# Kernel tuning notes

Hardware: AMD Instinct MI355X
Metric: run time of the kernel (lower is better)

## Reference

```python
import math, functools
import jax, jax.numpy as jnp
from jax import lax

D_MODEL = 2048
BATCH = 8
SEQ = 2048
DEPTH = 4

GRID_W = 64
CTX_LEN = 256
Q_BLOCK = 128
ROPE_BASE = 10000.0
NORM_EPS = 1e-6
N_MIXERS = 3

DA_HEAD_DIM = 64
DA_HEADS = D_MODEL // (2 * DA_HEAD_DIM)
DA_V_DIM = 2 * DA_HEAD_DIM

GQ_HEAD_DIM = 128
GQ_HEADS = D_MODEL // GQ_HEAD_DIM
GQ_KV_HEADS = GQ_HEADS // 4
GQ_Q_W = GQ_HEADS * GQ_HEAD_DIM
GQ_KV_W = GQ_KV_HEADS * GQ_HEAD_DIM

ML_NOPE_DIM = 128
ML_ROPE_DIM = 64
ML_V_DIM = 128
ML_HEADS = D_MODEL // ML_V_DIM
ML_Q_RANK = D_MODEL // 4
ML_KV_RANK = D_MODEL // 4


def rmsnorm(x, g):
    xf = x.astype(jnp.float32)
    y = xf * lax.rsqrt(jnp.mean(xf * xf, axis=-1, keepdims=True) + NORM_EPS)
    return (y * g.astype(jnp.float32)).astype(x.dtype)


def rope_1d(x, pos):
    half = x.shape[-1] // 2
    inv_freq = ROPE_BASE ** (-jnp.arange(half, dtype=jnp.float32) / half)
    ang = pos[:, None] * inv_freq[None, :]
    cos = jnp.cos(ang)[None, :, None, :]
    sin = jnp.sin(ang)[None, :, None, :]
    xf = x.astype(jnp.float32)
    x1, x2 = xf[..., :half], xf[..., half:]
    return jnp.concatenate([x1 * cos - x2 * sin, x1 * sin + x2 * cos], axis=-1).astype(x.dtype)


def rope_2d(x, rows, cols):
    d = x.shape[-1] // 2
    return jnp.concatenate([rope_1d(x[..., :d], rows), rope_1d(x[..., d:], cols)], axis=-1)


def grid_positions(n_tokens):
    n_rows = n_tokens // GRID_W
    rows = jnp.repeat(jnp.arange(n_rows, dtype=jnp.float32), GRID_W)
    cols = jnp.tile(jnp.arange(GRID_W, dtype=jnp.float32), n_rows)
    return rows, cols


def sweep_query_blocks(fn, qs):
    b, s = qs[0].shape[:2]
    nb = s // Q_BLOCK
    blocks = tuple(jnp.swapaxes(q.reshape((b, nb, Q_BLOCK) + q.shape[2:]), 0, 1) for q in qs)
    out = lax.map(lambda blk: fn(*blk), blocks)
    out = jnp.swapaxes(out, 0, 1)
    return out.reshape((b, s) + out.shape[3:])


def lambda_init_fn(layer):
    return 0.8 - 0.6 * math.exp(-0.3 * layer)


def diff_attn_core(q, k, v, lam):
    s = jnp.einsum('bqhnd,bkhnd->bhnqk', q, k).astype(jnp.float32) * (DA_HEAD_DIM ** -0.5)
    p = jax.nn.softmax(s, axis=-1)
    a = p[:, :, 0] - lam * p[:, :, 1]
    return jnp.einsum('bhqk,bkhe->bqhe', a.astype(v.dtype), v)


def diff_attn_mixer(xl, xc, need_ctx, *, rows, cols, w_in, lam_q1, lam_k1, lam_q2, lam_k2, subln_g, w_out, lambda_init):
    f32 = jnp.float32
    lam = (jnp.exp(jnp.sum(lam_q1.astype(f32) * lam_k1.astype(f32)))
           - jnp.exp(jnp.sum(lam_q2.astype(f32) * lam_k2.astype(f32))) + lambda_init)

    def project(x, use_rope):
        b, s, _ = x.shape
        q, k, v, g = jnp.split(x @ w_in, 4, axis=-1)
        q = q.reshape(b, s, 2 * DA_HEADS, DA_HEAD_DIM)
        k = k.reshape(b, s, 2 * DA_HEADS, DA_HEAD_DIM)
        if use_rope:
            q = rope_2d(q, rows, cols)
            k = rope_2d(k, rows, cols)
        q = q.reshape(b, s, DA_HEADS, 2, DA_HEAD_DIM)
        k = k.reshape(b, s, DA_HEADS, 2, DA_HEAD_DIM)
        v = v.reshape(b, s, DA_HEADS, DA_V_DIM)
        return q, k, v, g

    def finish(o, g):
        o = rmsnorm(o, subln_g) * (1.0 - lambda_init)
        o = o.reshape(o.shape[:2] + (D_MODEL,)) * jax.nn.silu(g)
        return o @ w_out

    ql, kl, vl, gl = project(xl, True)
    qc, kc, vc, gc = project(xc, False)
    k_all = jnp.concatenate([kl, kc], axis=1)
    v_all = jnp.concatenate([vl, vc], axis=1)
    ol = sweep_query_blocks(lambda q: diff_attn_core(q, k_all, v_all, lam), (ql,))
    yl = finish(ol, gl)
    yc = finish(diff_attn_core(qc, kc, vc, lam), gc) if need_ctx else None
    return yl, yc


def gqa_core(q, k, v):
    s = jnp.einsum('bqgrd,bkgd->bgrqk', q, k).astype(jnp.float32) * (GQ_HEAD_DIM ** -0.5)
    p = jax.nn.softmax(s, axis=-1)
    return jnp.einsum('bgrqk,bkgd->bqgrd', p.astype(v.dtype), v)


def gqa_mixer(xl, xc, need_ctx, *, rows, cols, w_in, q_norm_g, k_norm_g, w_out):
    rep = GQ_HEADS // GQ_KV_HEADS

    def project(x, use_rope):
        b, s, _ = x.shape
        q, k, v, g = jnp.split(x @ w_in, [GQ_Q_W, GQ_Q_W + GQ_KV_W, GQ_Q_W + 2 * GQ_KV_W], axis=-1)
        q = rmsnorm(q.reshape(b, s, GQ_HEADS, GQ_HEAD_DIM), q_norm_g)
        k = rmsnorm(k.reshape(b, s, GQ_KV_HEADS, GQ_HEAD_DIM), k_norm_g)
        v = v.reshape(b, s, GQ_KV_HEADS, GQ_HEAD_DIM)
        if use_rope:
            q = rope_2d(q, rows, cols)
            k = rope_2d(k, rows, cols)
        q = q.reshape(b, s, GQ_KV_HEADS, rep, GQ_HEAD_DIM)
        return q, k, v, g

    def finish(o, g):
        o = o.reshape(o.shape[:2] + (D_MODEL,)) * jax.nn.silu(g)
        return o @ w_out

    ql, kl, vl, gl = project(xl, True)
    qc, kc, vc, gc = project(xc, False)
    k_all = jnp.concatenate([kl, kc], axis=1)
    v_all = jnp.concatenate([vl, vc], axis=1)
    ol = sweep_query_blocks(lambda q: gqa_core(q, k_all, v_all), (ql,))
    yl = finish(ol, gl)
    yc = finish(gqa_core(qc, kc, vc), gc) if need_ctx else None
    return yl, yc


def mla_core(q_n, q_r, k_n, k_r, v):
    s = (jnp.einsum('bqhd,bkhd->bhqk', q_n, k_n).astype(jnp.float32)
         + jnp.einsum('bqhd,bkd->bhqk', q_r, k_r).astype(jnp.float32))
    p = jax.nn.softmax(s * ((ML_NOPE_DIM + ML_ROPE_DIM) ** -0.5), axis=-1)
    return jnp.einsum('bhqk,bkhd->bqhd', p.astype(v.dtype), v)


def mla_mixer(xl, xc, need_ctx, *, rows, cols, w_in, q_a_norm_g, w_q_b, kv_a_norm_g, w_kv_b, w_out):
    def project(x, use_rope):
        b, s, _ = x.shape
        q_a, kv_a, k_r, g = jnp.split(
            x @ w_in, [ML_Q_RANK, ML_Q_RANK + ML_KV_RANK, ML_Q_RANK + ML_KV_RANK + ML_ROPE_DIM], axis=-1)
        q = (rmsnorm(q_a, q_a_norm_g) @ w_q_b).reshape(b, s, ML_HEADS, ML_NOPE_DIM + ML_ROPE_DIM)
        q_n, q_r = q[..., :ML_NOPE_DIM], q[..., ML_NOPE_DIM:]
        kv = (rmsnorm(kv_a, kv_a_norm_g) @ w_kv_b).reshape(b, s, ML_HEADS, ML_NOPE_DIM + ML_V_DIM)
        k_n, v = kv[..., :ML_NOPE_DIM], kv[..., ML_NOPE_DIM:]
        k_r = k_r[:, :, None, :]
        if use_rope:
            q_r = rope_2d(q_r, rows, cols)
            k_r = rope_2d(k_r, rows, cols)
        return q_n, q_r, k_n, k_r[:, :, 0, :], v, g

    def finish(o, g):
        o = o.reshape(o.shape[:2] + (ML_HEADS * ML_V_DIM,)) * jax.nn.silu(g)
        return o @ w_out

    qnl, qrl, knl, krl, vl, gl = project(xl, True)
    qnc, qrc, knc, krc, vc, gc = project(xc, False)
    kn_all = jnp.concatenate([knl, knc], axis=1)
    kr_all = jnp.concatenate([krl, krc], axis=1)
    v_all = jnp.concatenate([vl, vc], axis=1)
    ol = sweep_query_blocks(lambda qn, qr: mla_core(qn, qr, kn_all, kr_all, v_all), (qnl, qrl))
    yl = finish(ol, gl)
    yc = finish(mla_core(qnc, qrc, knc, krc, vc), gc) if need_ctx else None
    return yl, yc


def sandwich_layer(h_lat, h_ctx, c, c_ctx, ada_w, ada_b, pre_g, post_g, mixer_fn, need_ctx):
    shift, scale, gate = jnp.split(jax.nn.silu(c)[:, None, :] @ ada_w + ada_b, 3, axis=-1)
    shift_c, scale_c, gate_c = jnp.split(jax.nn.silu(c_ctx)[None, None, :] @ ada_w + ada_b, 3, axis=-1)
    xl = rmsnorm(h_lat, pre_g) * (1.0 + scale) + shift
    xc = rmsnorm(h_ctx, pre_g) * (1.0 + scale_c) + shift_c
    yl, yc = mixer_fn(xl, xc, need_ctx)
    h_lat = h_lat + gate * rmsnorm(yl, post_g)
    if need_ctx:
        h_ctx = h_ctx + gate_c * rmsnorm(yc, post_g)
    return h_lat, h_ctx


def setup_inputs(seed: int = 0) -> dict:
    key = jax.random.key(seed)
    keys = iter(jax.random.split(key, 64))
    f32 = jnp.float32

    def dense(fan_in, fan_out, gain=1.0):
        return jax.random.normal(next(keys), (fan_in, fan_out), f32) * (gain * fan_in ** -0.5)

    def norm_gain(n):
        return 1.0 + 0.02 * jax.random.normal(next(keys), (n,), f32)

    def small(n, s):
        return s * jax.random.normal(next(keys), (n,), f32)

    p = {
        'x': jax.random.normal(next(keys), (BATCH, SEQ, D_MODEL), f32),
        'c': jax.random.normal(next(keys), (BATCH, D_MODEL), f32),
        'ctx': jax.random.normal(next(keys), (BATCH, CTX_LEN, D_MODEL), f32),
        'c_ctx': jax.random.normal(next(keys), (D_MODEL,), f32),
    }
    for l in range(DEPTH):
        kind = l % N_MIXERS
        pre = 'l%d_' % l
        p[pre + 'ada_w'] = dense(D_MODEL, 3 * D_MODEL, 0.5)
        p[pre + 'ada_b'] = small(3 * D_MODEL, 0.01)
        p[pre + 'pre_g'] = norm_gain(D_MODEL)
        p[pre + 'post_g'] = norm_gain(D_MODEL)
        if kind == 0:
            p[pre + 'w_in'] = dense(D_MODEL, 4 * D_MODEL)
            for name in ('lam_q1', 'lam_k1', 'lam_q2', 'lam_k2'):
                p[pre + name] = small(DA_HEAD_DIM, 0.1)
            p[pre + 'subln_g'] = norm_gain(DA_V_DIM)
        elif kind == 1:
            p[pre + 'w_in'] = dense(D_MODEL, GQ_Q_W + 2 * GQ_KV_W + D_MODEL)
            p[pre + 'q_norm_g'] = norm_gain(GQ_HEAD_DIM)
            p[pre + 'k_norm_g'] = norm_gain(GQ_HEAD_DIM)
        else:
            p[pre + 'w_in'] = dense(D_MODEL, ML_Q_RANK + ML_KV_RANK + ML_ROPE_DIM + D_MODEL)
            p[pre + 'q_a_norm_g'] = norm_gain(ML_Q_RANK)
            p[pre + 'w_q_b'] = dense(ML_Q_RANK, ML_HEADS * (ML_NOPE_DIM + ML_ROPE_DIM))
            p[pre + 'kv_a_norm_g'] = norm_gain(ML_KV_RANK)
            p[pre + 'w_kv_b'] = dense(ML_KV_RANK, ML_HEADS * (ML_NOPE_DIM + ML_V_DIM))
        p[pre + 'w_out'] = dense(D_MODEL, D_MODEL)
    return p


def reference(x, c, ctx, c_ctx,
              l0_ada_w, l0_ada_b, l0_pre_g, l0_post_g, l0_w_in, l0_lam_q1, l0_lam_k1, l0_lam_q2, l0_lam_k2, l0_subln_g, l0_w_out,
              l1_ada_w, l1_ada_b, l1_pre_g, l1_post_g, l1_w_in, l1_q_norm_g, l1_k_norm_g, l1_w_out,
              l2_ada_w, l2_ada_b, l2_pre_g, l2_post_g, l2_w_in, l2_q_a_norm_g, l2_w_q_b, l2_kv_a_norm_g, l2_w_kv_b, l2_w_out,
              l3_ada_w, l3_ada_b, l3_pre_g, l3_post_g, l3_w_in, l3_lam_q1, l3_lam_k1, l3_lam_q2, l3_lam_k2, l3_subln_g, l3_w_out):
    rows, cols = grid_positions(x.shape[1])
    common = [
        (l0_ada_w, l0_ada_b, l0_pre_g, l0_post_g),
        (l1_ada_w, l1_ada_b, l1_pre_g, l1_post_g),
        (l2_ada_w, l2_ada_b, l2_pre_g, l2_post_g),
        (l3_ada_w, l3_ada_b, l3_pre_g, l3_post_g),
    ]
    mixers = [
        functools.partial(diff_attn_mixer, rows=rows, cols=cols, w_in=l0_w_in, lam_q1=l0_lam_q1, lam_k1=l0_lam_k1,
                          lam_q2=l0_lam_q2, lam_k2=l0_lam_k2, subln_g=l0_subln_g, w_out=l0_w_out,
                          lambda_init=lambda_init_fn(0)),
        functools.partial(gqa_mixer, rows=rows, cols=cols, w_in=l1_w_in, q_norm_g=l1_q_norm_g,
# ... rest of the reference not shown
```

## Files before the change

### kernel.hip

```cpp
#include <hip/hip_runtime.h>
#include <hip/hip_cooperative_groups.h>
#include <cstdio>
#include <cstdint>
namespace cg = cooperative_groups;
#ifndef GOUT_SPLIT
#define GOUT_SPLIT 0
#endif
__device__ __forceinline__ int otid() { int t = threadIdx.x; asm volatile("" : "+v"(t)); return t; }
namespace pg8 {
#define PG8_LAS __attribute__((address_space(3)))
typedef unsigned short bf16_t;
typedef short bf16x8 __attribute__((ext_vector_type(8)));
typedef float f32x4 __attribute__((ext_vector_type(4)));
typedef unsigned u32x4 __attribute__((ext_vector_type(4)));
constexpr int BM = 256, BK = 64, HALF = 128, HTB = HALF * BK * 2  , STAGE_BYTES = 8 * HTB, NXCD = 8, WGM = 8;

__host__ __device__ __forceinline__ int lds_byte(int r, int c) { const int st = (r >> 4) * 2 + (c >> 5), rr = r & 15, cc = c & 31, ob = rr * 64 + cc * 2; return st * 1024 + (ob ^ (((ob >> 9) & 1) << 5)); }
__host__ __device__ __forceinline__ void stage_rc(int b, int& R, int& C) { const int st = b / 1024, sb = b % 1024, swz = sb ^ (((sb >> 9) & 1) << 5); R = (st >> 1) * 16 + swz / 64; C = (st & 1) * 32 + (swz % 64) / 2; }
__host__ __device__ __forceinline__ int perm32(int rho) { const int n = rho >> 4, i = rho & 15; return 8 * (i >> 2) + 4 * n + (i & 3); }

struct Unit { int pm, pn; };
struct Gemm { const bf16_t* A; const bf16_t* Bt; int M, N, K, ld; };

struct StaticOrder {
    int nM, nN, nwg, G, c; bool skip9 = false; bool one = false; int opm = 0, opn = 0;
    __host__ __device__ void init(int M, int N, int G_, int c_) { nM = M / BM; nN = N / BM; nwg = nM * nN; G = G_; c = c_; }
    __host__ __device__ bool next(int i, Unit& u) const {
        if (one) { if (i > 0) return false; u.pm = opm; u.pn = opn; return true; }
        const long L = (long)i * G + c; if (L >= nwg) return false;
        int wgid = (int)L; { const int q = nwg / NXCD, r = nwg % NXCD, xcd = wgid % NXCD, off = wgid / NXCD; wgid = (xcd < r ? xcd * (q + 1) : r * (q + 1) + (xcd - r) * q) + off; }
        const int nig = WGM * nN, gid = wgid / nig, fm = gid * WGM, gsz = (nM - fm) < WGM ? (nM - fm) : WGM;
        u.pm = fm + ((wgid % nig) % gsz); u.pn = (wgid % nig) / gsz; if (skip9) u.pm += u.pm >> 3; return true;
    }
    __device__ __forceinline__ void a_ready(const Unit&) const {}
    __device__ __forceinline__ void done(const Unit&) const {}
};
__device__ __forceinline__ unsigned cvt_pk_bf16(float lo, float hi) { unsigned r; asm volatile("v_cvt_pk_bf16_f32 %0, %1, %2" : "=v"(r) : "v"(lo), "v"(hi)); return r; }
template <class Epi, class Sched, bool ALIGN_EPI = false, bool SP2 = false>
__device__ __forceinline__ void gemm_phase(PG8_LAS unsigned char* lds, const Gemm g, const Sched& S, const Epi& E) {
    const int tid = otid(), wid = __builtin_amdgcn_readfirstlane(tid >> 6), lane = tid & 63, wr = wid >> 2, wc = wid & 3, fr = lane & 15, fq = lane >> 4;
    const int K = g.K, nt = K / BK, LD = g.ld;
    unsigned voffA[2], voffB[2];
#pragma unroll
// ... 106 lines not shown
#undef PG8_MMA
#undef PG8_WAIT_V
#undef PG8_WAIT_L
#undef PG8_BAR
#undef PG8_SCHED
}
}

constexpr int NB = 8, SEQ = 2048, CTXL = 256, TB = SEQ + CTXL  , MROWS = NB * TB  , DM = 2048;
constexpr float NORM_EPS = 1e-6f;
constexpr int NWAVES = 8;
constexpr int LDS_BYTES = 155648;
constexpr size_t MiB = 1u << 20;
constexpr size_t OFF_ADA = 0;
constexpr size_t OFF_BAR = 960 * 1024;
constexpr size_t OFF_WIN = 1 * MiB;
constexpr size_t OFF_WOUT = OFF_WIN + 32 * MiB;
constexpr size_t OFF_WQB = OFF_WOUT + 8 * MiB;
constexpr size_t OFF_WKVB = OFF_WQB + 3 * MiB;
constexpr size_t OFF_HB = OFF_WKVB + 4 * MiB;
constexpr size_t OFF_KR = OFF_HB + 72 * MiB;
constexpr size_t OFF_XN = OFF_KR + 3 * MiB;
constexpr size_t OFF_Q = OFF_XN + 72 * MiB;
constexpr size_t OFF_K = OFF_Q + 108 * MiB;
constexpr size_t OFF_V = OFF_K + 72 * MiB;
constexpr size_t OFF_G = OFF_V + 72 * MiB;
constexpr size_t WS_END = OFF_G + 72 * MiB;
constexpr int ADA_SPLIT = 16;

#define GAS __attribute__((address_space(1)))
#define LAS __attribute__((address_space(3)))
typedef unsigned short bf16_t;
typedef unsigned v4u __attribute__((ext_vector_type(4)));
typedef unsigned v2u __attribute__((ext_vector_type(2)));
typedef float f32x4 __attribute__((ext_vector_type(4)));
#define LDS_WAIT() asm volatile("s_waitcnt lgkmcnt(0)" ::: "memory")
// ... 4 lines not shown
__device__ __forceinline__ float bf1(bf16_t h) { return __builtin_bit_cast(float, (unsigned)h << 16); }
__device__ __forceinline__ float wave_sum(float v) {
#pragma unroll
    for (int o = 1; o < 64; o <<= 1) v += __shfl_xor(v, o);
    return v;
}
__device__ __forceinline__ float silu_f(float x) { return x / (1.f + __expf(-x)); }

enum { PH_PRO = 0, PH_ADA,
       PH_L0_ROW, PH_L0_GIN, PH_L0_ATT, PH_L0_GOUT,
       PH_L1_ROW, PH_L1_GIN, PH_L1_POST, PH_L1_ATT, PH_L1_GOUT,
       PH_L2_ROW, PH_L2_GIN, PH_L2_POST, PH_L2_GQ, PH_L2_GKV, PH_L2_ATT, PH_L2_GOUT,
       PH_L3_ROW, PH_L3_GIN, PH_L3_ATT, PH_L3_GOUT, PH_FIN, NPH };

struct EpiRoute {
    static constexpr bool PERM = false, AFTER_DRAIN = false;
    int ph; unsigned char* ws; int kq;
    __device__ __forceinline__ void operator()(const pg8::f32x4 (&acc)[2][2][4][2], const pg8::Unit& u, int wr, int wc, int fr, int fq) const {
        int ph_ = ph; asm volatile("" : "+s"(ph_));
        constexpr int BIG = 1 << 29;
        bf16_t* Qb = (bf16_t*)(ws + OFF_Q); bf16_t* Kb = (bf16_t*)(ws + OFF_K); bf16_t* Vb = (bf16_t*)(ws + OFF_V); bf16_t* Gb = (bf16_t*)(ws + OFF_G);
        int c1 = BIG, c2 = BIG, c3 = BIG, ld0 = 2048, ld1 = 2048, ld2 = 2048, ld3 = 2048, rope0 = 0, rope1 = 0, nvalid = BIG, mode = 0;
        bf16_t *d0 = Qb, *d1 = Qb, *d2 = Qb, *d3 = Qb;
        float qs0 = 1.f;
        if (ph_ == PH_L0_GIN || ph_ == PH_L3_GIN) { c1 = 2048; c2 = 4096; c3 = 6144; d1 = Kb; d2 = Vb; d3 = Gb; rope0 = rope1 = 1; qs0 = 0.125f * 1.4426950408889634f; }
        else if (ph_ == PH_L1_GIN) { c1 = 2048; c2 = 2560; c3 = 3072; d1 = Kb; ld1 = 512; d2 = Vb; ld2 = 512; d3 = Gb; }
        else if (ph_ == PH_L2_GIN) { d0 = Vb; ld0 = 1088; c1 = 1088; d1 = Gb; nvalid = 3136; }
        else if (ph_ == PH_L2_GQ) { ld0 = 3072; rope0 = 2; }
        else if (ph_ == PH_L2_GKV) { mode = 1; d0 = Kb; d1 = Vb; }
        else if (kq >= 0) { mode = 2; d0 = Vb + (size_t)kq * 2048 * 2048; }
        const int tb = u.pm % 9; const bool lat = tb < 8;
        float invf[4];
#pragma unroll
        for (int e = 0; e < 4; ++e) invf[e] = __builtin_amdgcn_exp2f(-(float)(4 * fq + e) * (13.287712379549449f / 16.f));
#pragma unroll
        for (int bj = 0; bj < 2; ++bj) {
            const int c0 = u.pn * 256 + bj * 128 + wc * 32;
            if (c0 >= nvalid) continue;
            bf16_t* dst; int ld, cl, rope; float scl = 1.f;
            if (mode == 1) { dst = bj ? d1 : d0; ld = 2048; cl = u.pn * 128 + wc * 32; rope = 0; }
            else if (c0 >= c3) { dst = d3; ld = ld3; cl = c0 - c3; rope = 0; }
            else if (c0 >= c2) { dst = d2; ld = ld2; cl = c0 - c2; rope = 0; }
            else if (c0 >= c1) { dst = d1; ld = ld1; cl = c0 - c1; rope = rope1; }
            else { dst = d0; ld = ld0; cl = c0; rope = rope0; scl = qs0; }
            const bool rp = lat && (rope == 1 || (rope == 2 && (c0 % 192) >= 128));
            const int par = (c0 >> 5) & 1;
            dst += cl + 4 * fq;
#pragma unroll
            for (int ai = 0; ai < 2; ++ai)
#pragma unroll
                for (int m = 0; m < 4; ++m) {
                    const size_t row = (mode == 2 ? (size_t)(u.pm / 9) * 256 : (size_t)u.pm * 256) + ai * 128 + wr * 64 + m * 16 + fr;
                    pg8::f32x4 v0 = acc[ai][bj][m][0] * scl, v1 = acc[ai][bj][m][1] * scl;
                    if (rp) {
                        const float pos = par ? (float)(16 * m + fr) : (float)(tb * 4 + 2 * ai + wr);
#pragma unroll
                        for (int e = 0; e < 4; ++e) { const float ang = pos * invf[e]; const float sn = __sinf(ang), cs = __cosf(ang);
                            const float a = v0[e], b = v1[e]; v0[e] = a * cs - b * sn; v1[e] = a * sn + b * cs; }
                    }
                    v2u w0, w1; w0.x = pg8::cvt_pk_bf16(v0[0], v0[1]); w0.y = pg8::cvt_pk_bf16(v0[2], v0[3]); w1.x = pg8::cvt_pk_bf16(v1[0], v1[1]); w1.y = pg8::cvt_pk_bf16(v1[2], v1[3]);
                    bf16_t* p = dst + row * ld;
                    *(v2u*)p = w0; *(v2u*)(p + 16) = w1;
                }
        }
    }
};

#ifndef ATT_ASYM
#define ATT_ASYM 0
#endif
namespace att {
using bf16x8 = __attribute__((ext_vector_type(8))) short;
using s16x4  = __attribute__((ext_vector_type(4))) short;
using f32x16 = __attribute__((ext_vector_type(16))) float;
using u32x4  = __attribute__((ext_vector_type(4))) unsigned;
constexpr int NW = 8, QBLK = 32, KVBLK = 64;
constexpr float THR = 8.f;
// ... 293 lines not shown
#undef GATE_STORE
#undef PVD0
#undef PSM
#undef SLOAD
#undef SWRITE
#undef SWAIT
#undef RESC
}
#undef SBAR
}

struct KArgs { const float* in[44]; float* out; unsigned char* ws; int ph_lo, ph_hi; };

#define PICK4(l, a, b, c, d) ((l) == 0 ? (a) : (l) == 1 ? (b) : (l) == 2 ? (c) : (d))

__device__ __forceinline__ void p0_transpose_item(const float* W, int K, int N, bf16_t* WT, LAS float* scr, int item, int lane) {
    const int nblk = N / 32, kb = item / nblk, nb = item % nblk, k0 = 64 * kb, n0 = 32 * nb;
#pragma unroll 8
    for (int i = 0; i < 32; ++i) { const int kk = 2 * i + (lane >> 5); scr[kk * 33 + (lane & 31)] = W[(size_t)(k0 + kk) * N + n0 + (lane & 31)]; }
    LDS_WAIT(); asm volatile("" ::: "memory");
    const int c = lane & 7;
#pragma unroll
    for (int j = 0; j < 4; ++j) { const int n = (lane >> 3) + 8 * j; const LAS float* s = scr + (8 * c) * 33 + n;
        v4u o; o.x = pk2(s[0 * 33], s[1 * 33]); o.y = pk2(s[2 * 33], s[3 * 33]); o.z = pk2(s[4 * 33], s[5 * 33]); o.w = pk2(s[6 * 33], s[7 * 33]);
        *(GAS v4u*)(WT + (size_t)(n0 + n) * K + k0 + 8 * c) = o; }
    LDS_WAIT(); asm volatile("" ::: "memory");
}

__device__ __forceinline__ void convert_layer_weights(const KArgs& A, int l, LAS unsigned char* lds, int wave, int lane) {
    const int gw = blockIdx.x * NWAVES + wave, NGW = gridDim.x * NWAVES;
    LAS float* scr = (LAS float*)(lds + 73728 + wave * 8448);
    const int Nin = l == 1 ? 5120 : (l == 2 ? 3136 : 8192), Iin = 32 * (Nin / 32);
    constexpr int IO = 32 * 64, IQ = 8 * 96, IKV = 8 * 128;
    const int nitems = Iin + IO + (l == 2 ? IQ + IKV : 0);
    const float* win = PICK4(l, A.in[8], A.in[19], A.in[27], A.in[37]); const float* wout = PICK4(l, A.in[14], A.in[22], A.in[32], A.in[43]);
    for (int it = gw; it < nitems; it += NGW) {
        int r = it;
        if (r < Iin) { p0_transpose_item(win, 2048, Nin, (bf16_t*)(A.ws + OFF_WIN), scr, r, lane); continue; } r -= Iin;
        if (r < IO) { p0_transpose_item(wout, 2048, 2048, (bf16_t*)(A.ws + OFF_WOUT), scr, r, lane); continue; } r -= IO;
        if (r < IQ) { p0_transpose_item(A.in[29], 512, 3072, (bf16_t*)(A.ws + OFF_WQB), scr, r, lane); continue; } r -= IQ;
        p0_transpose_item(A.in[31], 512, 4096, (bf16_t*)(A.ws + OFF_WKVB), scr, r, lane);
    }
    if (l == 2) {
        v4u* z = (v4u*)((bf16_t*)(A.ws + OFF_WIN) + (size_t)3136 * 2048); const int n16 = 192 * 2048 * 2 / 16;
        for (int i = blockIdx.x * 512 + otid(); i < n16; i += gridDim.x * 512) z[i] = (v4u){0u, 0u, 0u, 0u}; }
}

__device__ __forceinline__ void phase_prologue(const KArgs& A, LAS unsigned char* lds, int wave, int lane) {
    LAS float* sl = (LAS float*)lds;
    for (int i = otid(); i < 9 * 2048; i += 512) { const int v = i >> 11, k = i & 2047; const float x = v < 8 ? A.in[1][v * 2048 + k] : A.in[3][k]; sl[i] = silu_f(x); }
    __syncthreads();
    const int gw = blockIdx.x * NWAVES + wave, NGW = gridDim.x * NWAVES;
    float* part = (float*)(A.ws + OFF_G);
    for (int task = gw; task < 4 * 24 * ADA_SPLIT; task += NGW) {
        const int l = task / (24 * ADA_SPLIT), rem = task % (24 * ADA_SPLIT), cgp = rem / ADA_SPLIT, s = rem % ADA_SPLIT;
        constexpr int KS = 2048 / ADA_SPLIT;
        const float* W = PICK4(l, A.in[4], A.in[15], A.in[23], A.in[33]) + (size_t)(s * KS) * 6144 + cgp * 256 + lane * 4;
        f32x4 acc[9];
#pragma unroll
        for (int v = 0; v < 9; ++v) acc[v] = (f32x4){0.f, 0.f, 0.f, 0.f};
        for (int k0 = 0; k0 < KS; k0 += 8) {
            f32x4 w[8];
#pragma unroll
            for (int i = 0; i < 8; ++i) w[i] = *(const f32x4*)(W + (size_t)(k0 + i) * 6144);
#pragma unroll
            for (int i = 0; i < 8; ++i)
#pragma unroll
                for (int v = 0; v < 9; ++v) acc[v] += w[i] * sl[v * 2048 + s * KS + k0 + i];
        }
#pragma unroll
        for (int v = 0; v < 9; ++v) *(f32x4*)(part + ((size_t)(s * 4 + l) * 9 + v) * 6144 + cgp * 256 + lane * 4) = acc[v];
    }
    convert_layer_weights(A, 0, lds, wave, lane);
}

__device__ __forceinline__ void phase_ada_reduce(const KArgs& A) {
    const float* part = (const float*)(A.ws + OFF_G); float* ada = (float*)(A.ws + OFF_ADA);
    constexpr int NTOT = 4 * 9 * 6144;
    for (int i = blockIdx.x * 512 + otid(); i < NTOT; i += gridDim.x * 512) {
        const int l = i / (9 * 6144), c = i % 6144;
        float s = PICK4(l, A.in[5], A.in[16], A.in[24], A.in[34])[c];
#pragma unroll
        for (int k = 0; k < ADA_SPLIT; ++k) s += part[(size_t)k * NTOT + i];
        ada[i] = s;
    }
}

__device__ __forceinline__ void phase_rowpass(const KArgs& A, int l, int wave, int lane, bool dummy = false) {
    const bool first = (l == 0), last = (l == 4);
    const int gw = blockIdx.x * NWAVES + wave, NGW = gridDim.x * NWAVES;
    const float* ada = (const float*)(A.ws + OFF_ADA);
    const int lp = l - 1;
    const float* post_g = first ? nullptr : PICK4(lp, A.in[7], A.in[18], A.in[26], A.in[36]);
    const float* pre_g = last ? nullptr : PICK4(l, A.in[6], A.in[17], A.in[25], A.in[35]);
    const bf16_t* Y = (const bf16_t*)(A.ws + OFF_Q); bf16_t* XN = (bf16_t*)(A.ws + (dummy ? OFF_G : OFF_XN)); bf16_t* HB = (bf16_t*)(A.ws + OFF_HB);
    for (int r = gw; r < MROWS; r += NGW) {
        const int b = r / TB, t = r % TB; const bool lat = t < SEQ; const int v = lat ? b : 8;
        if (last && !lat) continue;
        const size_t hoff = lat ? ((size_t)b * SEQ + t) * DM : ((size_t)b * CTXL + (t - SEQ)) * DM;
        f32x4 h[8];
        if (l <= 1) { const float* hin = (lat ? A.in[0] : A.in[2]) + hoff;
#pragma unroll
            for (int j = 0; j < 8; ++j) h[j] = *(const f32x4*)(hin + 4 * lane + 256 * j); }
        else {
#pragma unroll
            for (int j = 0; j < 8; ++j) { const v2u w = *(const v2u*)(HB + (size_t)r * DM + 4 * lane + 256 * j); h[j] = (f32x4){bflo(w.x), bfhi(w.x), bflo(w.y), bfhi(w.y)}; } }
        if (!first) {
            f32x4 y[8]; float ss = 0.f;
#pragma unroll
            for (int j = 0; j < 8; ++j) {
                if (lat || !GOUT_SPLIT) { const v2u w = *(const v2u*)(Y + (size_t)r * DM + 4 * lane + 256 * j); y[j] = (f32x4){bflo(w.x), bfhi(w.x), bflo(w.y), bfhi(w.y)}; }
                else { y[j] = (f32x4){0.f, 0.f, 0.f, 0.f};
#pragma unroll
                    for (int kq = 0; kq < 4; ++kq) { const v2u w = *(const v2u*)((const bf16_t*)(A.ws + OFF_V) + ((size_t)kq * 2048 + (size_t)b * CTXL + (t - SEQ)) * DM + 4 * lane + 256 * j);
                        y[j] += (f32x4){bflo(w.x), bfhi(w.x), bflo(w.y), bfhi(w.y)}; } }
                ss += (y[j].x * y[j].x + y[j].y * y[j].y) + (y[j].z * y[j].z + y[j].w * y[j].w); }
            const float rstd = 1.f / sqrtf(wave_sum(ss) * (1.f / DM) + NORM_EPS);
            const float* gate = ada + ((size_t)lp * 9 + v) * 6144 + 4096;
#pragma unroll
            for (int j = 0; j < 8; ++j) { const int c = 4 * lane + 256 * j; const f32x4 gt = *(const f32x4*)(gate + c), pg = *(const f32x4*)(post_g + c);
                h[j] += gt * (y[j] * rstd * pg);
                if (last) *(f32x4*)(A.out + hoff + c) = h[j];
                else { v2u w; w.x = pk2(h[j].x, h[j].y); w.y = pk2(h[j].z, h[j].w); *(v2u*)((dummy ? (bf16_t*)(A.ws + OFF_K) : HB) + (size_t)r * DM + c) = w; } }
        }
        if (!last) {
            float ss = 0.f;
#pragma unroll
            for (int j = 0; j < 8; ++j) ss += (h[j].x * h[j].x + h[j].y * h[j].y) + (h[j].z * h[j].z + h[j].w * h[j].w);
            const float rstd = 1.f / sqrtf(wave_sum(ss) * (1.f / DM) + NORM_EPS);
            const float* shift = ada + ((size_t)l * 9 + v) * 6144; const float* scale = shift + 2048;
#pragma unroll
            for (int j = 0; j < 8; ++j) { const int c = 4 * lane + 256 * j; const f32x4 sh = *(const f32x4*)(shift + c), sc = *(const f32x4*)(scale + c), pg = *(const f32x4*)(pre_g + c);
                const f32x4 x = (h[j] * rstd * pg) * (sc + 1.f) + sh; v2u w; w.x = pk2(x.x, x.y); w.y = pk2(x.z, x.w);
                *(v2u*)(XN + (size_t)r * DM + c) = w; }
        }
    }
}

// ... 32 lines not shown
    for (int r = gw; r < MROWS; r += NGW) { const int t = r % TB; const bool lat = t < SEQ; const bf16_t* row = RAW + (size_t)r * 1088;
#pragma unroll
        for (int part = 0; part < 2; ++part) {
            const v4u w = *(const v4u*)(row + part * 512 + 8 * lane); float x[8]; float ss = 0.f;
#pragma unroll
            for (int i = 0; i < 4; ++i) { x[2 * i] = bflo(w[i]); x[2 * i + 1] = bfhi(w[i]); ss += x[2 * i] * x[2 * i] + x[2 * i + 1] * x[2 * i + 1]; }
            const float rstd = 1.f / sqrtf(wave_sum(ss) * (1.f / 512.f) + NORM_EPS);
            const float* g = (part ? A.in[30] : A.in[28]) + 8 * lane; v4u o;
#pragma unroll
            for (int i = 0; i < 4; ++i) o[i] = pk2(x[2 * i] * rstd * g[2 * i], x[2 * i + 1] * rstd * g[2 * i + 1]);
            *(v4u*)((part ? NKVA : NQA) + (size_t)r * 512 + 8 * lane) = o;
        }
        if (lane < 32) { const int half = lane >> 4, j = lane & 15; float x1 = bf1(row[1024 + 32 * half + j]), x2 = bf1(row[1024 + 32 * half + 16 + j]);
            if (lat) { const float pos = half ? (float)(t & 63) : (float)(t >> 6); const float ang = pos * __builtin_amdgcn_exp2f(-(float)j * (13.287712379549449f / 16.f));
                const float sn = __sinf(ang), cs = __cosf(ang); const float o1 = x1 * cs - x2 * sn, o2 = x1 * sn + x2 * cs; x1 = o1; x2 = o2; }
            KR[(size_t)r * 64 + 32 * half + j] = (bf16_t)f2bf(x1); KR[(size_t)r * 64 + 32 * half + 16 + j] = (bf16_t)f2bf(x2); }
    }
}

template <int DQK, int KW, bool DIFF, int SD, int QSP, int NBUF>
__device__ __forceinline__ void phase_attn(const KArgs& A, char* lds, int layer, bool need_ctx, int wave, int lane) {
    const bf16_t* Q = (const bf16_t*)(A.ws + OFF_Q); const bf16_t* K = (const bf16_t*)(A.ws + OFF_K); const bf16_t* V = (const bf16_t*)(A.ws + OFF_V);
    const bf16_t* G = (const bf16_t*)(A.ws + OFF_G); const bf16_t* KR = (const bf16_t*)(A.ws + OFF_KR); bf16_t* O = (bf16_t*)(A.ws + OFF_XN);
    float lam = 0.f, osc = 0.f; const float* subg = nullptr;
    if constexpr (DIFF) {
        const float* q1 = layer == 0 ? A.in[9] : A.in[38]; const float* k1 = layer == 0 ? A.in[10] : A.in[39];
        const float* q2 = layer == 0 ? A.in[11] : A.in[40]; const float* k2 = layer == 0 ? A.in[12] : A.in[41];
        const float linit = layer == 0 ? 0.2f : 0.55605820435704293f;
        lam = __expf(wave_sum(q1[lane] * k1[lane])) - __expf(wave_sum(q2[lane] * k2[lane])) + linit; osc = 1.f - linit;
        subg = layer == 0 ? A.in[13] : A.in[42];
    }
// ... 85 lines not shown

__global__ void __launch_bounds__(512) fwd_kernel(KArgs A0) {
    extern __shared__ __attribute__((aligned(16))) unsigned char lds[];
    cg::grid_group grid = cg::this_grid();
    LAS unsigned char* ldsl = (LAS unsigned char*)lds;
    volatile LAS unsigned* bst = (volatile LAS unsigned*)(ldsl + LDS_BYTES - 16);
    if (threadIdx.x < 4) bst[threadIdx.x] = 0u;
    __syncthreads();
    XcdBarrier xbar = xcd_barrier_post((unsigned*)(A0.ws + OFF_BAR), bst);
#ifndef REPMASK
#define REPMASK 0
#endif
    const int ph_lo = A0.ph_lo, ph_hi = A0.ph_hi;
    if (ph_lo < 0) grid.sync();
    for (int ph = ph_lo; ph < ph_hi; ++ph) {
      const bool is_att = (ph == PH_L0_ATT || ph == PH_L1_ATT || ph == PH_L2_ATT || ph == PH_L3_ATT);
      const bool is_gemm = (ph == PH_L0_GIN || ph == PH_L1_GIN || ph == PH_L2_GIN || ph == PH_L3_GIN || ph == PH_L0_GOUT || ph == PH_L1_GOUT || ph == PH_L2_GOUT || ph == PH_L3_GOUT || ph == PH_L2_GQ || ph == PH_L2_GKV);
      const int nrep = (((REPMASK & 1) && is_att) || ((REPMASK & 2) && is_gemm) || ((REPMASK & 4) && ph == PH_PRO) || ((REPMASK & 8) && ph == PH_L0_ATT) || ((REPMASK & 16) && ph == PH_L1_ATT) || ((REPMASK & 32) && ph == PH_L2_ATT) || ((REPMASK & 64) && ph == PH_L0_GIN) || ((REPMASK & 128) && ph == PH_L0_GOUT)) ? 2 : 1;
      for (int rp = 0; rp < nrep; ++rp) {
        if (rp) xcd_barrier(xbar);
        const int tid_ = otid(); const int lane = tid_ & 63, wave = __builtin_amdgcn_readfirstlane(tid_ >> 6);
        const KArgs __attribute__((address_space(4)))* ap_ = (const KArgs __attribute__((address_space(4)))*)__builtin_amdgcn_kernarg_segment_ptr();
        asm volatile("" : "+s"(ap_));
        const KArgs& A = *(const KArgs*)ap_;
        unsigned char* ws = A.ws;
#ifndef PM
#define PM 0xff
#endif
#ifndef ATT_NBUF
#define ATT_NBUF 3
#endif
#define ATT_SD0 (ATT_NBUF == 3 ? 1 : ATT_SD)
#ifndef ATT_SD
#define ATT_SD 2
#endif
        if (ph == PH_PRO) { if (PM & 1) phase_prologue(A, ldsl, wave, lane); }
        else if (ph == PH_ADA) phase_ada_reduce(A);
        else if (ph == PH_L0_ROW || ph == PH_L1_ROW || ph == PH_L2_ROW || ph == PH_L3_ROW || ph == PH_FIN)
            { if (REPMASK & 512) { phase_rowpass(A, ph == PH_L0_ROW ? 0 : ph == PH_L1_ROW ? 1 : ph == PH_L2_ROW ? 2 : ph == PH_L3_ROW ? 3 : 4, wave, lane, true); xcd_barrier(xbar); }
              if (ph == PH_L1_ROW || ph == PH_L2_ROW || ph == PH_L3_ROW) convert_layer_weights(A, ph == PH_L1_ROW ? 1 : ph == PH_L2_ROW ? 2 : 3, ldsl, wave, lane);
              if (PM & 2) phase_rowpass(A, ph == PH_L0_ROW ? 0 : ph == PH_L1_ROW ? 1 : ph == PH_L2_ROW ? 2 : ph == PH_L3_ROW ? 3 : 4, wave, lane); }
        else if (ph == PH_L1_POST) { if (PM & 4) phase_post_gqa(A, wave, lane); }
        else if (ph == PH_L2_POST) { if (PM & 4) phase_post_mla(A, wave, lane); }
        else if (ph == PH_L0_ATT || ph == PH_L3_ATT) { if (PM & 8) phase_attn<64, 128, true, ATT_SD0, 0, ATT_NBUF>(A, (char*)lds, ph == PH_L0_ATT ? 0 : 3, ph == PH_L0_ATT, wave, lane); }
        else if (ph == PH_L1_ATT) { if (PM & 16) phase_attn<128, 128, false, ATT_SD0, 4, ATT_NBUF>(A, (char*)lds, 1, true, wave, lane); }
        else if (ph == PH_L2_ATT) { if (PM & 32) phase_attn<192, 192, false, 1, 3, ATT_NBUF>(A, (char*)lds, 2, true, wave, lane); }
        else if (PM & 64) {
            bf16_t* XN = (bf16_t*)(ws + OFF_XN);
            const bool is_gout = (ph == PH_L0_GOUT || ph == PH_L1_GOUT || ph == PH_L2_GOUT || ph == PH_L3_GOUT);
            const int npass = (GOUT_SPLIT && is_gout && ph != PH_L3_GOUT) ? 2 : 1;
            for (int pass = 0; pass < npass; ++pass) {
            pg8::Gemm g; EpiRoute E; E.ph = ph; E.ws = ws; E.kq = -1;
            g.A = XN; g.M = MROWS; g.K = 2048; g.ld = 2048;
            if (ph == PH_L0_GIN || ph == PH_L3_GIN) { g.Bt = (const bf16_t*)(ws + OFF_WIN); g.N = 8192; }
            else if (ph == PH_L1_GIN) { g.Bt = (const bf16_t*)(ws + OFF_WIN); g.N = 5120; }
            else if (ph == PH_L2_GIN) { g.Bt = (const bf16_t*)(ws + OFF_WIN); g.N = 3328; }
            else if (ph == PH_L2_GQ) { g.K = 512; g.ld = 512; g.Bt = (const bf16_t*)(ws + OFF_WQB); g.N = 3072; }
            else if (ph == PH_L2_GKV) { g.A = XN + (size_t)MROWS * 512; g.K = 512; g.ld = 512; g.Bt = (const bf16_t*)(ws + OFF_WKVB); g.N = 4096; }
            else { const int l = ph == PH_L0_GOUT ? 0 : ph == PH_L1_GOUT ? 1 : ph == PH_L2_GOUT ? 2 : 3; g.Bt = (const bf16_t*)(ws + OFF_WOUT); g.N = 2048; (void)l; }
            pg8::StaticOrder S; S.init(g.M, g.N, (int)gridDim.x, (int)blockIdx.x);
            if (is_gout && (GOUT_SPLIT || ph == PH_L3_GOUT)) {
                if (pass == 0) { S.init(NB * SEQ, g.N, (int)gridDim.x, (int)blockIdx.x); S.skip9 = true; }
                else { const int c = (int)blockIdx.x, tq = c >> 2, kq = c & 3; S.one = true; S.opm = (tq >> 3) * 9 + 8; S.opn = tq & 7;
                    g.A += kq * 512; g.Bt += kq * 512; g.K = 512; E.kq = kq; }
            }
            pg8::gemm_phase<EpiRoute, pg8::StaticOrder, true, true>(ldsl, g, S, E);
            }
        }
      }
        if (ph + 1 < ph_hi && ph != PH_L2_GQ) xcd_barrier(xbar);
    }
    if (REPMASK & 256) { for (int i = 0; i < 20; ++i) xcd_barrier(xbar); }
}

#ifndef MK_ONE_LAUNCH
#define MK_ONE_LAUNCH 1
#endif
extern "C" void kernel_launch(void* const* d_in, const int* in_sizes, int n_in, void* d_out, int out_size, void* d_ws, size_t ws_size, hipStream_t stream) {
    static int grid = 0;
    if (grid == 0) {
        if (n_in != 44 || out_size != NB * SEQ * DM || ws_size < WS_END) { fprintf(stderr, "kernel_launch: unexpected shapes n_in %d out %d ws %zu (need %zu)\n", n_in, out_size, ws_size, (size_t)WS_END); grid = -1; return; }
        int dev = 0, cus = 0, per_cu = 0;
        hipGetDevice(&dev); hipDeviceGetAttribute(&cus, hipDeviceAttributeMultiprocessorCount, dev);
        if (hipFuncSetAttribute((const void*)fwd_kernel, hipFuncAttributeMaxDynamicSharedMemorySize, LDS_BYTES) != hipSuccess) { fprintf(stderr, "kernel_launch: hipFuncSetAttribute failed\n"); grid = -1; return; }
        if (hipOccupancyMaxActiveBlocksPerMultiprocessor(&per_cu, (const void*)fwd_kernel, 512, LDS_BYTES) != hipSuccess || per_cu < 1) { fprintf(stderr, "kernel_launch: occupancy query gave %d\n", per_cu); per_cu = 1; }
        (void)hipGetLastError();
        grid = cus * per_cu; if (grid > 256) grid = 256;
// ... 17 lines not shown
```

Before: 5.473 ms.

## Convert all layer weights in prologue, keep fp32 residual, permute epilogue for 128-bit stores

Weight transposition for all four layers now happens once in the prologue into separate per-layer buffers, instead of converting each layer's weights during its row pass. The residual stream is kept in fp32 (the output buffer plus a context buffer) rather than round-tripped through bf16. Weight rows and RoPE key columns are permuted so the GEMM epilogue can write one 128-bit store per fragment instead of two 64-bit stores. Debug repeat and GOUT split paths are removed, and the workspace grows to hold all layers' weights.

```diff
diff --git a/kernel.hip b/kernel.hip
--- a/kernel.hip
+++ b/kernel.hip
@@ -23,10 +23,9 @@
 struct Gemm { const bf16_t* A; const bf16_t* Bt; int M, N, K, ld; };
 
 struct StaticOrder {
-    int nM, nN, nwg, G, c; bool skip9 = false; bool one = false; int opm = 0, opn = 0;
+    int nM, nN, nwg, G, c; bool skip9 = false;
     __host__ __device__ void init(int M, int N, int G_, int c_) { nM = M / BM; nN = N / BM; nwg = nM * nN; G = G_; c = c_; }
     __host__ __device__ bool next(int i, Unit& u) const {
-        if (one) { if (i > 0) return false; u.pm = opm; u.pn = opn; return true; }
         const long L = (long)i * G + c; if (L >= nwg) return false;
         int wgid = (int)L; { const int q = nwg / NXCD, r = nwg % NXCD, xcd = wgid % NXCD, off = wgid / NXCD; wgid = (xcd < r ? xcd * (q + 1) : r * (q + 1) + (xcd - r) * q) + off; }
         const int nig = WGM * nN, gid = wgid / nig, fm = gid * WGM, gsz = (nM - fm) < WGM ? (nM - fm) : WGM;
@@ -163,12 +162,15 @@
 constexpr size_t MiB = 1u << 20;
 constexpr size_t OFF_ADA = 0;
 constexpr size_t OFF_BAR = 960 * 1024;
-constexpr size_t OFF_WIN = 1 * MiB;
-constexpr size_t OFF_WOUT = OFF_WIN + 32 * MiB;
-constexpr size_t OFF_WQB = OFF_WOUT + 8 * MiB;
+constexpr size_t OFF_WIN0 = 1 * MiB;
+constexpr size_t OFF_WIN1 = OFF_WIN0 + 32 * MiB;
+constexpr size_t OFF_WIN2 = OFF_WIN1 + 20 * MiB;
+constexpr size_t OFF_WIN3 = OFF_WIN2 + 13 * MiB;
+constexpr size_t OFF_WOUT = OFF_WIN3 + 32 * MiB;
+constexpr size_t OFF_WQB = OFF_WOUT + 32 * MiB;
 constexpr size_t OFF_WKVB = OFF_WQB + 3 * MiB;
-constexpr size_t OFF_HB = OFF_WKVB + 4 * MiB;
-constexpr size_t OFF_KR = OFF_HB + 72 * MiB;
+constexpr size_t OFF_HCTX = OFF_WKVB + 4 * MiB;
+constexpr size_t OFF_KR = OFF_HCTX + 16 * MiB;
 constexpr size_t OFF_XN = OFF_KR + 3 * MiB;
 constexpr size_t OFF_Q = OFF_XN + 72 * MiB;
 constexpr size_t OFF_K = OFF_Q + 108 * MiB;
@@ -203,8 +205,8 @@
        PH_L3_ROW, PH_L3_GIN, PH_L3_ATT, PH_L3_GOUT, PH_FIN, NPH };
 
 struct EpiRoute {
-    static constexpr bool PERM = false, AFTER_DRAIN = false;
-    int ph; unsigned char* ws; int kq;
+    static constexpr bool PERM = true, AFTER_DRAIN = false;
+    int ph; unsigned char* ws;
     __device__ __forceinline__ void operator()(const pg8::f32x4 (&acc)[2][2][4][2], const pg8::Unit& u, int wr, int wc, int fr, int fq) const {
         int ph_ = ph; asm volatile("" : "+s"(ph_));
         constexpr int BIG = 1 << 29;
@@ -217,7 +219,6 @@
         else if (ph_ == PH_L2_GIN) { d0 = Vb; ld0 = 1088; c1 = 1088; d1 = Gb; nvalid = 3136; }
         else if (ph_ == PH_L2_GQ) { ld0 = 3072; rope0 = 2; }
         else if (ph_ == PH_L2_GKV) { mode = 1; d0 = Kb; d1 = Vb; }
-        else if (kq >= 0) { mode = 2; d0 = Vb + (size_t)kq * 2048 * 2048; }
         const int tb = u.pm % 9; const bool lat = tb < 8;
         float invf[4];
 #pragma unroll
@@ -234,12 +235,12 @@
             else { dst = d0; ld = ld0; cl = c0; rope = rope0; scl = qs0; }
             const bool rp = lat && (rope == 1 || (rope == 2 && (c0 % 192) >= 128));
             const int par = (c0 >> 5) & 1;
-            dst += cl + 4 * fq;
+            dst += cl + 8 * fq;
 #pragma unroll
             for (int ai = 0; ai < 2; ++ai)
 #pragma unroll
                 for (int m = 0; m < 4; ++m) {
-                    const size_t row = (mode == 2 ? (size_t)(u.pm / 9) * 256 : (size_t)u.pm * 256) + ai * 128 + wr * 64 + m * 16 + fr;
+                    const size_t row = (size_t)u.pm * 256 + ai * 128 + wr * 64 + m * 16 + fr;
                     pg8::f32x4 v0 = acc[ai][bj][m][0] * scl, v1 = acc[ai][bj][m][1] * scl;
                     if (rp) {
                         const float pos = par ? (float)(16 * m + fr) : (float)(tb * 4 + 2 * ai + wr);
@@ -247,9 +248,8 @@
                         for (int e = 0; e < 4; ++e) { const float ang = pos * invf[e]; const float sn = __sinf(ang), cs = __cosf(ang);
                             const float a = v0[e], b = v1[e]; v0[e] = a * cs - b * sn; v1[e] = a * sn + b * cs; }
                     }
-                    v2u w0, w1; w0.x = pg8::cvt_pk_bf16(v0[0], v0[1]); w0.y = pg8::cvt_pk_bf16(v0[2], v0[3]); w1.x = pg8::cvt_pk_bf16(v1[0], v1[1]); w1.y = pg8::cvt_pk_bf16(v1[2], v1[3]);
-                    bf16_t* p = dst + row * ld;
-                    *(v2u*)p = w0; *(v2u*)(p + 16) = w1;
+                    v4u w; w.x = pg8::cvt_pk_bf16(v0[0], v0[1]); w.y = pg8::cvt_pk_bf16(v0[2], v0[3]); w.z = pg8::cvt_pk_bf16(v1[0], v1[1]); w.w = pg8::cvt_pk_bf16(v1[2], v1[3]);
+                    *(v4u*)(dst + row * ld) = w;
                 }
         }
     }
@@ -573,8 +573,9 @@
 
 #define PICK4(l, a, b, c, d) ((l) == 0 ? (a) : (l) == 1 ? (b) : (l) == 2 ? (c) : (d))
 
-__device__ __forceinline__ void p0_transpose_item(const float* W, int K, int N, bf16_t* WT, LAS float* scr, int item, int lane) {
+__device__ __forceinline__ void p0_transpose_item(const float* W, int K, int N, bf16_t* WT, LAS float* scr, int item, int lane, int pmode = 0) {
     const int nblk = N / 32, kb = item / nblk, nb = item % nblk, k0 = 64 * kb, n0 = 32 * nb;
+    const bool pg = (pmode == 1 && n0 < 4096) || (pmode == 2 && (n0 % 192) >= 128);
 #pragma unroll 8
     for (int i = 0; i < 32; ++i) { const int kk = 2 * i + (lane >> 5); scr[kk * 33 + (lane & 31)] = W[(size_t)(k0 + kk) * N + n0 + (lane & 31)]; }
     LDS_WAIT(); asm volatile("" ::: "memory");
@@ -582,27 +583,9 @@
 #pragma unroll
     for (int j = 0; j < 4; ++j) { const int n = (lane >> 3) + 8 * j; const LAS float* s = scr + (8 * c) * 33 + n;
         v4u o; o.x = pk2(s[0 * 33], s[1 * 33]); o.y = pk2(s[2 * 33], s[3 * 33]); o.z = pk2(s[4 * 33], s[5 * 33]); o.w = pk2(s[6 * 33], s[7 * 33]);
-        *(GAS v4u*)(WT + (size_t)(n0 + n) * K + k0 + 8 * c) = o; }
+        const int nr = pg ? (8 * ((n >> 2) & 3) + 4 * (n >> 4) + (n & 3)) : n;
+        *(GAS v4u*)(WT + (size_t)(n0 + nr) * K + k0 + 8 * c) = o; }
     LDS_WAIT(); asm volatile("" ::: "memory");
-}
-
-__device__ __forceinline__ void convert_layer_weights(const KArgs& A, int l, LAS unsigned char* lds, int wave, int lane) {
-    const int gw = blockIdx.x * NWAVES + wave, NGW = gridDim.x * NWAVES;
-    LAS float* scr = (LAS float*)(lds + 73728 + wave * 8448);
-    const int Nin = l == 1 ? 5120 : (l == 2 ? 3136 : 8192), Iin = 32 * (Nin / 32);
-    constexpr int IO = 32 * 64, IQ = 8 * 96, IKV = 8 * 128;
-    const int nitems = Iin + IO + (l == 2 ? IQ + IKV : 0);
-    const float* win = PICK4(l, A.in[8], A.in[19], A.in[27], A.in[37]); const float* wout = PICK4(l, A.in[14], A.in[22], A.in[32], A.in[43]);
-    for (int it = gw; it < nitems; it += NGW) {
-        int r = it;
-        if (r < Iin) { p0_transpose_item(win, 2048, Nin, (bf16_t*)(A.ws + OFF_WIN), scr, r, lane); continue; } r -= Iin;
-        if (r < IO) { p0_transpose_item(wout, 2048, 2048, (bf16_t*)(A.ws + OFF_WOUT), scr, r, lane); continue; } r -= IO;
-        if (r < IQ) { p0_transpose_item(A.in[29], 512, 3072, (bf16_t*)(A.ws + OFF_WQB), scr, r, lane); continue; } r -= IQ;
-        p0_transpose_item(A.in[31], 512, 4096, (bf16_t*)(A.ws + OFF_WKVB), scr, r, lane);
-    }
-    if (l == 2) {
-        v4u* z = (v4u*)((bf16_t*)(A.ws + OFF_WIN) + (size_t)3136 * 2048); const int n16 = 192 * 2048 * 2 / 16;
-        for (int i = blockIdx.x * 512 + otid(); i < n16; i += gridDim.x * 512) z[i] = (v4u){0u, 0u, 0u, 0u}; }
 }
 
 __device__ __forceinline__ void phase_prologue(const KArgs& A, LAS unsigned char* lds, int wave, int lane) {
@@ -630,7 +613,22 @@
 #pragma unroll
         for (int v = 0; v < 9; ++v) *(f32x4*)(part + ((size_t)(s * 4 + l) * 9 + v) * 6144 + cgp * 256 + lane * 4) = acc[v];
     }
-    convert_layer_weights(A, 0, lds, wave, lane);
+    LAS float* scr = (LAS float*)(lds + 73728 + wave * 8448);
+    constexpr int I0 = 32 * 256, I1 = 32 * 160, I2 = 32 * 98, IO = 32 * 64, IQ = 8 * 96, IKV = 8 * 128;
+    constexpr int NITEMS = 2 * I0 + I1 + I2 + 4 * IO + IQ + IKV;
+    for (int it = gw; it < NITEMS; it += NGW) {
+        int r = it;
+        if (r < I0) { p0_transpose_item(A.in[8], 2048, 8192, (bf16_t*)(A.ws + OFF_WIN0), scr, r, lane, 1); continue; } r -= I0;
+        if (r < I0) { p0_transpose_item(A.in[37], 2048, 8192, (bf16_t*)(A.ws + OFF_WIN3), scr, r, lane, 1); continue; } r -= I0;
+        if (r < I1) { p0_transpose_item(A.in[19], 2048, 5120, (bf16_t*)(A.ws + OFF_WIN1), scr, r, lane); continue; } r -= I1;
+        if (r < I2) { p0_transpose_item(A.in[27], 2048, 3136, (bf16_t*)(A.ws + OFF_WIN2), scr, r, lane); continue; } r -= I2;
+        if (r < 4 * IO) { const int l = r / IO; p0_transpose_item(PICK4(l, A.in[14], A.in[22], A.in[32], A.in[43]), 2048, 2048, (bf16_t*)(A.ws + OFF_WOUT) + (size_t)l * 2048 * 2048, scr, r % IO, lane); continue; } r -= 4 * IO;
+        if (r < IQ) { p0_transpose_item(A.in[29], 512, 3072, (bf16_t*)(A.ws + OFF_WQB), scr, r, lane, 2); continue; } r -= IQ;
+        p0_transpose_item(A.in[31], 512, 4096, (bf16_t*)(A.ws + OFF_WKVB), scr, r, lane);
+    }
+    { v4u* z = (v4u*)((bf16_t*)(A.ws + OFF_WIN2) + (size_t)3136 * 2048); const int n16 = 192 * 2048 * 2 / 16;
+      unsigned zz = 0u; asm volatile("" : "+v"(zz));
+      for (int i = blockIdx.x * 512 + otid(); i < n16; i += gridDim.x * 512) z[i] = (v4u){zz, zz, zz, zz}; }
 }
 
 __device__ __forceinline__ void phase_ada_reduce(const KArgs& A) {
@@ -652,18 +650,16 @@
     const int lp = l - 1;
     const float* post_g = first ? nullptr : PICK4(lp, A.in[7], A.in[18], A.in[26], A.in[36]);
     const float* pre_g = last ? nullptr : PICK4(l, A.in[6], A.in[17], A.in[25], A.in[35]);
-    const bf16_t* Y = (const bf16_t*)(A.ws + OFF_Q); bf16_t* XN = (bf16_t*)(A.ws + (dummy ? OFF_G : OFF_XN)); bf16_t* HB = (bf16_t*)(A.ws + OFF_HB);
+    const bf16_t* Y = (const bf16_t*)(A.ws + OFF_Q); bf16_t* XN = (bf16_t*)(A.ws + (dummy ? OFF_G : OFF_XN)); float* hctx = (float*)(A.ws + OFF_HCTX);
     for (int r = gw; r < MROWS; r += NGW) {
         const int b = r / TB, t = r % TB; const bool lat = t < SEQ; const int v = lat ? b : 8;
         if (last && !lat) continue;
         const size_t hoff = lat ? ((size_t)b * SEQ + t) * DM : ((size_t)b * CTXL + (t - SEQ)) * DM;
+        const float* hin = (l <= 1 ? (lat ? A.in[0] : A.in[2]) : (lat ? (const float*)A.out : (const float*)hctx)) + hoff;
+        float* hout = dummy ? (float*)(A.ws + OFF_K) + (size_t)r * DM : (lat ? A.out : hctx) + hoff;
         f32x4 h[8];
-        if (l <= 1) { const float* hin = (lat ? A.in[0] : A.in[2]) + hoff;
-#pragma unroll
-            for (int j = 0; j < 8; ++j) h[j] = *(const f32x4*)(hin + 4 * lane + 256 * j); }
-        else {
-#pragma unroll
-            for (int j = 0; j < 8; ++j) { const v2u w = *(const v2u*)(HB + (size_t)r * DM + 4 * lane + 256 * j); h[j] = (f32x4){bflo(w.x), bfhi(w.x), bflo(w.y), bfhi(w.y)}; } }
+#pragma unroll
+        for (int j = 0; j < 8; ++j) h[j] = *(const f32x4*)(hin + 4 * lane + 256 * j);
         if (!first) {
             f32x4 y[8]; float ss = 0.f;
 #pragma unroll
@@ -678,9 +674,7 @@
             const float* gate = ada + ((size_t)lp * 9 + v) * 6144 + 4096;
 #pragma unroll
             for (int j = 0; j < 8; ++j) { const int c = 4 * lane + 256 * j; const f32x4 gt = *(const f32x4*)(gate + c), pg = *(const f32x4*)(post_g + c);
-                h[j] += gt * (y[j] * rstd * pg);
-                if (last) *(f32x4*)(A.out + hoff + c) = h[j];
-                else { v2u w; w.x = pk2(h[j].x, h[j].y); w.y = pk2(h[j].z, h[j].w); *(v2u*)((dummy ? (bf16_t*)(A.ws + OFF_K) : HB) + (size_t)r * DM + c) = w; } }
+                h[j] += gt * (y[j] * rstd * pg); *(f32x4*)(hout + c) = h[j]; }
         }
         if (!last) {
             float ss = 0.f;
@@ -743,7 +737,8 @@
         if (lane < 32) { const int half = lane >> 4, j = lane & 15; float x1 = bf1(row[1024 + 32 * half + j]), x2 = bf1(row[1024 + 32 * half + 16 + j]);
             if (lat) { const float pos = half ? (float)(t & 63) : (float)(t >> 6); const float ang = pos * __builtin_amdgcn_exp2f(-(float)j * (13.287712379549449f / 16.f));
                 const float sn = __sinf(ang), cs = __cosf(ang); const float o1 = x1 * cs - x2 * sn, o2 = x1 * sn + x2 * cs; x1 = o1; x2 = o2; }
-            KR[(size_t)r * 64 + 32 * half + j] = (bf16_t)f2bf(x1); KR[(size_t)r * 64 + 32 * half + 16 + j] = (bf16_t)f2bf(x2); }
+            const int g1 = 8 * ((j >> 2) & 3) + (j & 3);
+            KR[(size_t)r * 64 + 32 * half + g1] = (bf16_t)f2bf(x1); KR[(size_t)r * 64 + 32 * half + g1 + 4] = (bf16_t)f2bf(x2); }
     }
 }
 
@@ -859,11 +854,7 @@
     const int ph_lo = A0.ph_lo, ph_hi = A0.ph_hi;
     if (ph_lo < 0) grid.sync();
     for (int ph = ph_lo; ph < ph_hi; ++ph) {
-      const bool is_att = (ph == PH_L0_ATT || ph == PH_L1_ATT || ph == PH_L2_ATT || ph == PH_L3_ATT);
-      const bool is_gemm = (ph == PH_L0_GIN || ph == PH_L1_GIN || ph == PH_L2_GIN || ph == PH_L3_GIN || ph == PH_L0_GOUT || ph == PH_L1_GOUT || ph == PH_L2_GOUT || ph == PH_L3_GOUT || ph == PH_L2_GQ || ph == PH_L2_GKV);
-      const int nrep = (((REPMASK & 1) && is_att) || ((REPMASK & 2) && is_gemm) || ((REPMASK & 4) && ph == PH_PRO) || ((REPMASK & 8) && ph == PH_L0_ATT) || ((REPMASK & 16) && ph == PH_L1_ATT) || ((REPMASK & 32) && ph == PH_L2_ATT) || ((REPMASK & 64) && ph == PH_L0_GIN) || ((REPMASK & 128) && ph == PH_L0_GOUT)) ? 2 : 1;
-      for (int rp = 0; rp < nrep; ++rp) {
-        if (rp) xcd_barrier(xbar);
+      {
         const int tid_ = otid(); const int lane = tid_ & 63, wave = __builtin_amdgcn_readfirstlane(tid_ >> 6);
         const KArgs __attribute__((address_space(4)))* ap_ = (const KArgs __attribute__((address_space(4)))*)__builtin_amdgcn_kernarg_segment_ptr();
         asm volatile("" : "+s"(ap_));
@@ -882,9 +873,7 @@
         if (ph == PH_PRO) { if (PM & 1) phase_prologue(A, ldsl, wave, lane); }
         else if (ph == PH_ADA) phase_ada_reduce(A);
         else if (ph == PH_L0_ROW || ph == PH_L1_ROW || ph == PH_L2_ROW || ph == PH_L3_ROW || ph == PH_FIN)
-            { if (REPMASK & 512) { phase_rowpass(A, ph == PH_L0_ROW ? 0 : ph == PH_L1_ROW ? 1 : ph == PH_L2_ROW ? 2 : ph == PH_L3_ROW ? 3 : 4, wave, lane, true); xcd_barrier(xbar); }
-              if (ph == PH_L1_ROW || ph == PH_L2_ROW || ph == PH_L3_ROW) convert_layer_weights(A, ph == PH_L1_ROW ? 1 : ph == PH_L2_ROW ? 2 : 3, ldsl, wave, lane);
-              if (PM & 2) phase_rowpass(A, ph == PH_L0_ROW ? 0 : ph == PH_L1_ROW ? 1 : ph == PH_L2_ROW ? 2 : ph == PH_L3_ROW ? 3 : 4, wave, lane); }
+            { if (PM & 2) phase_rowpass(A, ph == PH_L0_ROW ? 0 : ph == PH_L1_ROW ? 1 : ph == PH_L2_ROW ? 2 : ph == PH_L3_ROW ? 3 : 4, wave, lane); }
         else if (ph == PH_L1_POST) { if (PM & 4) phase_post_gqa(A, wave, lane); }
         else if (ph == PH_L2_POST) { if (PM & 4) phase_post_mla(A, wave, lane); }
         else if (ph == PH_L0_ATT || ph == PH_L3_ATT) { if (PM & 8) phase_attn<64, 128, true, ATT_SD0, 0, ATT_NBUF>(A, (char*)lds, ph == PH_L0_ATT ? 0 : 3, ph == PH_L0_ATT, wave, lane); }
@@ -893,29 +882,21 @@
         else if (PM & 64) {
             bf16_t* XN = (bf16_t*)(ws + OFF_XN);
             const bool is_gout = (ph == PH_L0_GOUT || ph == PH_L1_GOUT || ph == PH_L2_GOUT || ph == PH_L3_GOUT);
-            const int npass = (GOUT_SPLIT && is_gout && ph != PH_L3_GOUT) ? 2 : 1;
-            for (int pass = 0; pass < npass; ++pass) {
-            pg8::Gemm g; EpiRoute E; E.ph = ph; E.ws = ws; E.kq = -1;
+            pg8::Gemm g; EpiRoute E; E.ph = ph; E.ws = ws;
             g.A = XN; g.M = MROWS; g.K = 2048; g.ld = 2048;
-            if (ph == PH_L0_GIN || ph == PH_L3_GIN) { g.Bt = (const bf16_t*)(ws + OFF_WIN); g.N = 8192; }
-            else if (ph == PH_L1_GIN) { g.Bt = (const bf16_t*)(ws + OFF_WIN); g.N = 5120; }
-            else if (ph == PH_L2_GIN) { g.Bt = (const bf16_t*)(ws + OFF_WIN); g.N = 3328; }
+            if (ph == PH_L0_GIN || ph == PH_L3_GIN) { g.Bt = (const bf16_t*)(ws + (ph == PH_L0_GIN ? OFF_WIN0 : OFF_WIN3)); g.N = 8192; }
+            else if (ph == PH_L1_GIN) { g.Bt = (const bf16_t*)(ws + OFF_WIN1); g.N = 5120; }
+            else if (ph == PH_L2_GIN) { g.Bt = (const bf16_t*)(ws + OFF_WIN2); g.N = 3328; }
             else if (ph == PH_L2_GQ) { g.K = 512; g.ld = 512; g.Bt = (const bf16_t*)(ws + OFF_WQB); g.N = 3072; }
             else if (ph == PH_L2_GKV) { g.A = XN + (size_t)MROWS * 512; g.K = 512; g.ld = 512; g.Bt = (const bf16_t*)(ws + OFF_WKVB); g.N = 4096; }
-            else { const int l = ph == PH_L0_GOUT ? 0 : ph == PH_L1_GOUT ? 1 : ph == PH_L2_GOUT ? 2 : 3; g.Bt = (const bf16_t*)(ws + OFF_WOUT); g.N = 2048; (void)l; }
+            else { const int l = ph == PH_L0_GOUT ? 0 : ph == PH_L1_GOUT ? 1 : ph == PH_L2_GOUT ? 2 : 3; g.Bt = (const bf16_t*)(ws + OFF_WOUT) + (size_t)l * 2048 * 2048; g.N = 2048; }
             pg8::StaticOrder S; S.init(g.M, g.N, (int)gridDim.x, (int)blockIdx.x);
-            if (is_gout && (GOUT_SPLIT || ph == PH_L3_GOUT)) {
-                if (pass == 0) { S.init(NB * SEQ, g.N, (int)gridDim.x, (int)blockIdx.x); S.skip9 = true; }
-                else { const int c = (int)blockIdx.x, tq = c >> 2, kq = c & 3; S.one = true; S.opm = (tq >> 3) * 9 + 8; S.opn = tq & 7;
-                    g.A += kq * 512; g.Bt += kq * 512; g.K = 512; E.kq = kq; }
-            }
+            if (ph == PH_L3_GOUT) { S.init(NB * SEQ, g.N, (int)gridDim.x, (int)blockIdx.x); S.skip9 = true; }
             pg8::gemm_phase<EpiRoute, pg8::StaticOrder, true, true>(ldsl, g, S, E);
-            }
         }
       }
-        if (ph + 1 < ph_hi && ph != PH_L2_GQ) xcd_barrier(xbar);
-    }
-    if (REPMASK & 256) { for (int i = 0; i < 20; ++i) xcd_barrier(xbar); }
+        if (ph + 1 < ph_hi && ph != PH_L2_GQ) { unsigned* bp_ = xbar.bar; asm volatile("" : "+s"(bp_)); XcdBarrier xb_ = xbar; xb_.bar = bp_; xcd_barrier(xb_); }
+    }
 }
 
 #ifndef MK_ONE_LAUNCH
```

New measurement: 5.341 ms, median of 2. 2.4% less time.
